# Kernel tuning notes

Measured on AMD Instinct MI355X. Metric: run time of the kernel, lower is better.

## Reference

```python
"""One hybrid decoder layer: adaLN-modulated pre-RMSNorm, a single combined input projection feeding two parallel causal token mixers
(gated DeltaNet with short conv, chunked; forgetting attention with QK-norm, swept in 128-query blocks), each widened with a SiLU gate
path and projected to D_MODEL, merged by per-channel sigmoid branch gates, one output projection, adaLN-gated residual.

Inputs:  x (BATCH, SEQ, D_MODEL) float32, c (BATCH, D_MODEL) float32, plus parameters.
Output:  (BATCH, SEQ, D_MODEL).
"""
import jax, jax.numpy as jnp
from jax import lax
import numpy as np

D_MODEL = 1024
BATCH = 8
SEQ = 8192
DEPTH = 1

HEAD_DIM = 128
N_HEADS_GDN = 4
N_HEADS_FOX = 4
W_GDN = N_HEADS_GDN * HEAD_DIM
W_FOX = N_HEADS_FOX * HEAD_DIM
CONV_WIDTH = 4
CHUNK = 64
Q_BLOCK = 128
EPS = 1e-6
SPLITS = (W_GDN, W_GDN, W_GDN, N_HEADS_GDN, N_HEADS_GDN, W_GDN,
          W_FOX, W_FOX, W_FOX, N_HEADS_FOX, W_FOX,
          D_MODEL, D_MODEL)
D_IN = 4 * W_GDN + 2 * N_HEADS_GDN + 4 * W_FOX + N_HEADS_FOX + 2 * D_MODEL


def rmsnorm(x, g):
    xf = x.astype(jnp.float32)
    y = xf * lax.rsqrt(jnp.mean(xf * xf, axis=-1, keepdims=True) + EPS)
    return (y * g.astype(jnp.float32)).astype(x.dtype)


def l2norm(x):
    xf = x.astype(jnp.float32)
    return xf * lax.rsqrt(jnp.sum(xf * xf, axis=-1, keepdims=True) + EPS)


def causal_conv_silu(u, w):
    K = w.shape[0]
    T = u.shape[1]
    up = jnp.pad(u, ((0, 0), (K - 1, 0), (0, 0)))
    y = sum(up[:, i:i + T] * w[i] for i in range(K))
    return jax.nn.silu(y)


def gated_delta_rule(q, k, v, g, beta):
    '''Chunked gated delta rule. q,k (B,T,H,Dk) l2-normalised, v (B,T,H,Dv), g (B,T,H) log-decay <= 0, beta (B,T,H).
    State S (Dk,Dv): S_t = a_t (I - b_t k_t k_t^T) S_{t-1} + b_t k_t v_t^T, o_t = S_t^T q_t. Returns (B,T,H,Dv) float32.'''
    B, T, H, Dk = q.shape
    Dv = v.shape[-1]
    N = T // CHUNK
    f32 = jnp.float32
    q = q.astype(f32) * (Dk ** -0.5)

    def to_chunks(a):
        a = a.astype(f32).reshape((B, N, CHUNK, H) + a.shape[3:])
        return jnp.swapaxes(a, 2, 3)

    qc, kc, vc = to_chunks(q), to_chunks(k), to_chunks(v)
    gc, bc = to_chunks(g), to_chunks(beta)
    g_cum = jnp.cumsum(gc, axis=-1)
    idx = jnp.arange(CHUNK)
    causal = idx[:, None] >= idx[None, :]
    strict = idx[:, None] > idx[None, :]
    diff = g_cum[..., :, None] - g_cum[..., None, :]
    decay = jnp.where(causal, jnp.exp(jnp.where(causal, diff, 0.0)), 0.0)
    k_beta = kc * bc[..., None]
    v_beta = vc * bc[..., None]
    L = jnp.where(strict, jnp.einsum('bnhcd,bnhsd->bnhcs', k_beta, kc) * decay, 0.0)
    eye = jnp.eye(CHUNK, dtype=f32)
    Tm = lax.linalg.triangular_solve(eye + L, jnp.broadcast_to(eye, L.shape), left_side=True, lower=True)
    u = jnp.einsum('bnhcs,bnhse->bnhce', Tm, v_beta)
    w = jnp.einsum('bnhcs,bnhsd->bnhcd', Tm, k_beta * jnp.exp(g_cum)[..., None])
    qk = jnp.einsum('bnhcd,bnhsd->bnhcs', qc, kc) * decay

    def step(S, inp):
        q_i, k_i, u_i, w_i, qk_i, g_i = inp
        v_new = u_i - jnp.einsum('bhcd,bhde->bhce', w_i, S)
        o = jnp.einsum('bhcd,bhde->bhce', q_i * jnp.exp(g_i)[..., None], S) + jnp.einsum('bhcs,bhse->bhce', qk_i, v_new)
        g_last = g_i[..., -1]
        S = S * jnp.exp(g_last)[..., None, None] + jnp.einsum(
            'bhcd,bhce->bhde', k_i * jnp.exp(g_last[..., None] - g_i)[..., None], v_new)
        return S, o

    xs = tuple(jnp.moveaxis(a, 1, 0) for a in (qc, kc, u, w, qk, g_cum))
    S0 = jnp.zeros((B, H, Dk, Dv), f32)
    _, o = lax.scan(step, S0, xs)
    return o.transpose(1, 0, 3, 2, 4).reshape(B, T, H, Dv)


def forgetting_attention(q, k, v, log_f):
    '''Causal softmax attention with logit[t,s] = q_t.k_s/sqrt(D) + C[t] - C[s], C = cumsum(log f).
    q,k,v (B,T,H,D), log_f (B,T,H) float32. Swept over 128-query blocks. Returns (B,T,H,D).'''
    B, T, H, D = q.shape
    nb = T // Q_BLOCK
    cT = jnp.cumsum(log_f, axis=1).transpose(0, 2, 1)
    qb = q.reshape(B, nb, Q_BLOCK, H, D).transpose(1, 0, 2, 3, 4)
    cb = cT.reshape(B, H, nb, Q_BLOCK).transpose(2, 0, 1, 3)
    kpos = jnp.arange(T)
    scale = D ** -0.5

    def block(args):
        q_i, c_i, i = args
        s = jnp.einsum('bqhd,bkhd->bhqk', q_i, k).astype(jnp.float32) * scale
        s = s + c_i[..., :, None] - cT[:, :, None, :]
        qpos = i * Q_BLOCK + jnp.arange(Q_BLOCK)
        s = jnp.where(qpos[:, None] >= kpos[None, :], s, -jnp.inf)
        p = jax.nn.softmax(s, axis=-1)
        return jnp.einsum('bhqk,bkhd->bqhd', p.astype(v.dtype), v)

    o = lax.map(block, (qb, cb, jnp.arange(nb)))
    return o.transpose(1, 0, 2, 3, 4).reshape(B, T, H, D)


def setup_inputs(seed: int = 0) -> dict:
    key = jax.random.key(seed)
    ks = jax.random.split(key, 18)
    D = D_MODEL
    nrm = jax.random.normal
    x = nrm(ks[0], (BATCH, SEQ, D), jnp.float32)
    c = nrm(ks[1], (BATCH, D), jnp.float32)
    w_ada = 0.1 * nrm(ks[2], (D, 3 * D), jnp.float32) * D ** -0.5
    b_ada = 0.02 * nrm(ks[3], (3 * D,), jnp.float32)
    g_norm = 1.0 + 0.05 * nrm(ks[4], (D,), jnp.float32)
    w_in = nrm(ks[5], (D, D_IN), jnp.float32) * D ** -0.5
    conv_w = nrm(ks[6], (CONV_WIDTH, 3 * W_GDN), jnp.float32) * CONV_WIDTH ** -0.5
    A_log = jnp.log(jax.random.uniform(ks[7], (N_HEADS_GDN,), jnp.float32, 1.0, 16.0))
    dt = jnp.exp(jax.random.uniform(ks[8], (N_HEADS_GDN,), jnp.float32, np.log(1e-3), np.log(1e-1)))
    dt_bias = dt + jnp.log(-jnp.expm1(-dt))
    g_gdn_out = 1.0 + 0.05 * nrm(ks[9], (HEAD_DIM,), jnp.float32)
    g_q_fox = 1.0 + 0.05 * nrm(ks[10], (HEAD_DIM,), jnp.float32)
    g_k_fox = 1.0 + 0.05 * nrm(ks[11], (HEAD_DIM,), jnp.float32)
    b_f = jax.random.uniform(ks[12], (N_HEADS_FOX,), jnp.float32, 1.0, 5.0)
    w_o_gdn = nrm(ks[13], (W_GDN, D), jnp.float32) * W_GDN ** -0.5
    w_o_fox = nrm(ks[14], (W_FOX, D), jnp.float32) * W_FOX ** -0.5
    w_out = nrm(ks[15], (D, D), jnp.float32) * D ** -0.5
    return {'x': x, 'c': c, 'w_ada': w_ada, 'b_ada': b_ada, 'g_norm': g_norm, 'w_in': w_in,
            'conv_w': conv_w, 'A_log': A_log, 'dt_bias': dt_bias, 'g_gdn_out': g_gdn_out,
            'g_q_fox': g_q_fox, 'g_k_fox': g_k_fox, 'b_f': b_f, 'w_o_gdn': w_o_gdn,
            'w_o_fox': w_o_fox, 'w_out': w_out}


def reference(x, c, w_ada, b_ada, g_norm, w_in, conv_w, A_log, dt_bias, g_gdn_out,
              g_q_fox, g_k_fox, b_f, w_o_gdn, w_o_fox, w_out):
    B, T, _ = x.shape
    f32 = jnp.float32
    split_idx = np.cumsum(SPLITS)[:-1].tolist()
    for _layer in range(DEPTH):
        mod = (c @ w_ada + b_ada)[:, None, :]
        shift, scale, gate = jnp.split(mod, 3, axis=-1)
        h = rmsnorm(x, g_norm) * (1.0 + scale) + shift
        proj = h @ w_in
        (qa, ka, va, a_a, b_a, za, qf, kf, vf, f_f, zf, ga, gf) = jnp.split(proj, split_idx, axis=-1)

        qkv = causal_conv_silu(jnp.concatenate([qa, ka, va], axis=-1), conv_w)
        qa, ka, va = jnp.split(qkv, 3, axis=-1)
        qa = l2norm(qa.reshape(B, T, N_HEADS_GDN, HEAD_DIM))
        ka = l2norm(ka.reshape(B, T, N_HEADS_GDN, HEAD_DIM))
        va = va.reshape(B, T, N_HEADS_GDN, HEAD_DIM)
        g_dec = -jnp.exp(A_log.astype(f32)) * jax.nn.softplus(a_a.astype(f32) + dt_bias.astype(f32))
        beta = jax.nn.sigmoid(b_a.astype(f32))
        o_a = gated_delta_rule(qa, ka, va, g_dec, beta).astype(x.dtype)
        o_a = rmsnorm(o_a, g_gdn_out) * jax.nn.silu(za.reshape(B, T, N_HEADS_GDN, HEAD_DIM))
        y_a = o_a.reshape(B, T, W_GDN) @ w_o_gdn

        qf = rmsnorm(qf.reshape(B, T, N_HEADS_FOX, HEAD_DIM), g_q_fox)
        kf = rmsnorm(kf.reshape(B, T, N_HEADS_FOX, HEAD_DIM), g_k_fox)
        vf = vf.reshape(B, T, N_HEADS_FOX, HEAD_DIM)
        log_f = jax.nn.log_sigmoid(f_f.astype(f32) + b_f.astype(f32))
        o_f = forgetting_attention(qf, kf, vf, log_f)
        o_f = o_f * jax.nn.silu(zf.reshape(B, T, N_HEADS_FOX, HEAD_DIM))
        y_f = o_f.reshape(B, T, W_FOX) @ w_o_fox

        merged = jax.nn.sigmoid(ga) * y_a + jax.nn.sigmoid(gf) * y_f
        x = x + gate * (merged @ w_out)
    return x
```

## Files before the change

### kernel.hip

```cpp
#include <hip/hip_runtime.h>
#include <hip/hip_bf16.h>
#include <hip/hip_cooperative_groups.h>
#include <cstdio>
#include <cstdint>
namespace cg = cooperative_groups;
#ifndef REPEAT_PH
#define REPEAT_PH -1
#endif
#ifndef PH_MASK
#define PH_MASK 127
#endif

constexpr int NBATCH = 8, SEQ = 8192, DM = 1024, MTOK = NBATCH * SEQ, NHEAD = 4, HDIM = 128;
constexpr int DIN = 6156, NPROJ = 6144;
constexpr size_t WS_CTRL = 0;
constexpr size_t WS_MOD = 4096;
constexpr size_t WS_WSMALL = WS_MOD + (size_t)NBATCH * 3072 * 4;
constexpr size_t WS_WIN_T = WS_WSMALL + 12 * 1024 * 4;
constexpr size_t WS_WO2_T = WS_WIN_T + (size_t)NPROJ * 1024 * 2;
constexpr size_t WS_WOUT2_T = WS_WO2_T + (size_t)2048 * 512 * 2;
constexpr size_t WS_GDEC = WS_WOUT2_T + (size_t)1024 * 2048 * 2;
constexpr size_t WS_BETA = WS_GDEC + (size_t)MTOK * 16;
constexpr size_t WS_LOGF = WS_BETA + (size_t)MTOK * 16;
constexpr size_t WS_KBIAS = WS_LOGF + (size_t)MTOK * 16;
constexpr size_t WS_HB = WS_KBIAS + (size_t)MTOK * 16;
constexpr size_t WS_GQKV = WS_HB + (size_t)MTOK * 1024 * 2;
constexpr size_t WS_FQKV = WS_GQKV + (size_t)MTOK * 1536 * 2;
constexpr size_t WS_ZG = WS_FQKV + (size_t)3 * MTOK * 512 * 2;
constexpr size_t WS_PREPB = WS_ZG + (size_t)MTOK * 3072 * 2;
constexpr size_t WS_END = WS_PREPB + (size_t)4096 * 8704;
static_assert(WS_WIN_T % 256 == 0 && WS_HB % 256 == 0 && WS_ZG % 256 == 0, "align");

struct Params {
    const float* x; const float* c; const float* w_ada; const float* b_ada; const float* g_norm; const float* w_in;
    const float* conv_w; const float* A_log; const float* dt_bias; const float* g_gdn_out; const float* g_q_fox; const float* g_k_fox;
    const float* b_f; const float* w_o_gdn; const float* w_o_fox; const float* w_out;
    float* out; unsigned char* ws;
};

__device__ __forceinline__ float bf2f(unsigned short u) { return __uint_as_float((unsigned)u << 16); }
typedef __bf16 bf16v2_t __attribute__((ext_vector_type(2)));
typedef float f32v2_t __attribute__((ext_vector_type(2)));
__device__ __forceinline__ unsigned pk_bf16(float lo, float hi) { unsigned r; asm volatile("v_cvt_pk_bf16_f32 %0, %1, %2" : "=v"(r) : "v"(lo), "v"(hi)); return r; }
__device__ __forceinline__ unsigned pk_bf16c(float lo, float hi) { const bf16v2_t r = __builtin_convertvector((f32v2_t){lo, hi}, bf16v2_t); return __builtin_bit_cast(unsigned, r); }
__device__ __forceinline__ float sigmoidf_(float v) { return 1.f / (1.f + __expf(-v)); }
__device__ __forceinline__ float siluf_(float v) { return v / (1.f + __expf(-v)); }
__device__ __forceinline__ float softplusf_(float v) { return fmaxf(v, 0.f) + log1pf(__expf(-fabsf(v))); }
#define WG_BARRIER() do { asm volatile("s_waitcnt vmcnt(0) lgkmcnt(0)" ::: "memory"); __builtin_amdgcn_s_barrier(); asm volatile("" ::: "memory"); } while (0)

namespace pg8 {
#define PG8_LAS __attribute__((address_space(3)))
typedef unsigned short bf16_t;
typedef short bf16x8 __attribute__((ext_vector_type(8)));
typedef float f32x4 __attribute__((ext_vector_type(4)));
typedef unsigned u32x4 __attribute__((ext_vector_type(4)));
constexpr int BM = 256, BK = 64, HALF = 128, HTB = HALF * BK * 2  , STAGE_BYTES = 8 * HTB, NXCD = 8, WGM = 8;

__host__ __device__ __forceinline__ int lds_byte(int r, int c) { const int st = (r >> 4) * 2 + (c >> 5), rr = r & 15, cc = c & 31, ob = rr * 64 + cc * 2; return st * 1024 + (ob ^ (((ob >> 9) & 1) << 5)); }
__host__ __device__ __forceinline__ void stage_rc(int b, int& R, int& C) { const int st = b / 1024, sb = b % 1024, swz = sb ^ (((sb >> 9) & 1) << 5); R = (st >> 1) * 16 + swz / 64; C = (st & 1) * 32 + (swz % 64) / 2; }
__host__ __device__ __forceinline__ int perm32(int rho) { const int n = rho >> 4, i = rho & 15; return 8 * (i >> 2) + 4 * n + (i & 3); }

struct Unit { int pm, pn; };
struct Gemm { const bf16_t* A; const bf16_t* Bt; int M, N, K, lda, ldb; };
// ... 323 lines not shown
#pragma unroll
        for (int r = 0; r < 16; ++r) { p0[r] = NEG; p1[r] = NEG; } return; }
    { const char* bb = K_lds + 2 * SHM_K + NW * 64 * 4 + KB * 256 + hi * 16;
      const f32x4 b0 = *(const f32x4*)(bb), b1 = *(const f32x4*)(bb + 32), b2 = *(const f32x4*)(bb + 64), b3 = *(const f32x4*)(bb + 96);
      const f32x4 c0 = *(const f32x4*)(bb + 128), c1 = *(const f32x4*)(bb + 160), c2 = *(const f32x4*)(bb + 192), c3 = *(const f32x4*)(bb + 224);
      p0 = (f32x16){b0[0], b0[1], b0[2], b0[3], b1[0], b1[1], b1[2], b1[3], b2[0], b2[1], b2[2], b2[3], b3[0], b3[1], b3[2], b3[3]};
      p1 = (f32x16){c0[0], c0[1], c0[2], c0[3], c1[0], c1[1], c1[2], c1[3], c2[0], c2[1], c2[2], c2[3], c3[0], c3[1], c3[2], c3[3]}; }
    const char* kb[4];
#pragma unroll
    for (int dd = 0; dd < 4; ++dd) kb[dd] = K_lds + KB * SHM_K + KSWZ(r32, (dd * 16 + hi * 8) * 2);
#pragma unroll
    for (int d0 = 0; d0 < 8; ++d0) { const char* a = kb[d0 & 3] + (d0 >> 2) * 128;
        bf16x8 b0 = *reinterpret_cast<const bf16x8*>(a);
        bf16x8 b1 = *reinterpret_cast<const bf16x8*>(a + 32 * 256);
        p0 = __builtin_amdgcn_mfma_f32_32x32x16_bf16(b0, qr[d0], p0, 0, 0, 0);
        p1 = __builtin_amdgcn_mfma_f32_32x32x16_bf16(b1, qr[d0], p1, 0, 0, 0); }
}
template <int VB, bool SK>
__device__ __forceinline__ void pv_tile(f32x16* o, int vb0, bf16x8 pa0, bf16x8 pa1, bf16x8 pa2, bf16x8 pa3, bool act) {
    if (SK && !act) return;
#define TRRD(dst, off) asm volatile("ds_read_b64_tr_b16 %0, %1 offset:%2" : "=&v"(dst) : "v"(vb0), "i"(off) : "memory")
#define PV_D0(d0) do { s16x4 l0, l1, l2, l3, h0, h1, h2, h3; constexpr int b_ = VB * SHM_V + v_rd_off(d0, 0, 0);     \
        TRRD(l0, b_); TRRD(h0, b_ + 2048); TRRD(l1, b_ + 4096); TRRD(h1, b_ + 6144); TRRD(l2, b_ + 8192); TRRD(h2, b_ + 10240); TRRD(l3, b_ + 12288); TRRD(h3, b_ + 14336); \
        asm volatile("s_waitcnt lgkmcnt(0)" ::: "memory"); SBAR();                 \
        o[d0] = __builtin_amdgcn_mfma_f32_32x32x16_bf16(pa0, (bf16x8){l0[0], l0[1], l0[2], l0[3], h0[0], h0[1], h0[2], h0[3]}, o[d0], 0, 0, 0);   \
        o[d0] = __builtin_amdgcn_mfma_f32_32x32x16_bf16(pa1, (bf16x8){l1[0], l1[1], l1[2], l1[3], h1[0], h1[1], h1[2], h1[3]}, o[d0], 0, 0, 0);   \
        o[d0] = __builtin_amdgcn_mfma_f32_32x32x16_bf16(pa2, (bf16x8){l2[0], l2[1], l2[2], l2[3], h2[0], h2[1], h2[2], h2[3]}, o[d0], 0, 0, 0);   \
        o[d0] = __builtin_amdgcn_mfma_f32_32x32x16_bf16(pa3, (bf16x8){l3[0], l3[1], l3[2], l3[3], h3[0], h3[1], h3[2], h3[3]}, o[d0], 0, 0, 0); } while (0)
    PV_D0(0); PV_D0(1); PV_D0(2); PV_D0(3);
#undef PV_D0
#undef TRRD
}

template <class TIn, class TOut> struct BlockRef { const TIn* Q; const TIn* K; const TIn* V; TOut* O; const float* KB; const unsigned short* Z; int P0; };
template <class TIn> struct Seam {
    bf16x8 qr[8];
    bf16x8 st_v0, st_v1, st_k0, st_k1; float st_b; f32x4 sf0, sf1, sf2, sf3;
    f32x4 tq[16];
};
__device__ __forceinline__ int swa_jlo(int P0, int W) { const int lowk = P0 - W + 1; return lowk > 0 ? lowk / KVBLK : 0; }
#define ROW(p, k0, rr) ((p) + (size_t)((k0) + (rr)) * D + sc)
#define VMW() asm volatile("s_waitcnt vmcnt(0)" ::: "memory")
#define VMWN(n) asm volatile("s_waitcnt vmcnt(%0)" :: "i"(n) : "memory")
#define SLOAD_H(Kp, Vp, Bp, k0) do { S.st_v0 = load8<TIn>(ROW(Vp, k0, sr)); S.st_v1 = load8<TIn>(ROW(Vp, k0, 32 + sr)); S.st_b = (Bp)[(k0) + (r32 | (hi << 5))]; \
                         S.st_k0 = load8<TIn>(ROW(Kp, k0, sr)); S.st_k1 = load8<TIn>(ROW(Kp, k0, 32 + sr)); } while (0)
#define SWRITE_HK(bf) do { *(bf16x8*)(K_lds + (bf) * SHM_K + kws) = S.st_k0; *(bf16x8*)(K_lds + (bf) * SHM_K + kws + 32 * 256) = S.st_k1; if (wid == 0) *(float*)(K_lds + 2 * SHM_K + NW * 64 * 4 + (bf) * 256 + (r32 | (hi << 5)) * 4) = S.st_b; } while (0)
#define SWRITE_HV(bf) do { *(bf16x8*)(V_lds + (bf) * SHM_V + vst0) = S.st_v0; *(bf16x8*)(V_lds + (bf) * SHM_V + vst1) = S.st_v1; } while (0)
#define SWRITE_H(bf) do { SWRITE_HV(bf); SWRITE_HK(bf); } while (0)
#define SLOAD_F(p, k0) do { S.sf0 = *(const f32x4*)ROW(p, k0, sr); S.sf1 = *(const f32x4*)(ROW(p, k0, sr) + 4);                \
                            S.sf2 = *(const f32x4*)ROW(p, k0, 32 + sr); S.sf3 = *(const f32x4*)(ROW(p, k0, 32 + sr) + 4); } while (0)
#define SWRITE_KF(bf) do { *(bf16x8*)(K_lds + (bf) * SHM_K + kws) = pack8(S.sf0, S.sf1); *(bf16x8*)(K_lds + (bf) * SHM_K + kws + 32 * 256) = pack8(S.sf2, S.sf3); } while (0)
#define SWRITE_VF(bf) do { *(bf16x8*)(V_lds + (bf) * SHM_V + vst0) = pack8(S.sf0, S.sf1); *(bf16x8*)(V_lds + (bf) * SHM_V + vst1) = pack8(S.sf2, S.sf3); } while (0)
template <class TIn, class TOut>
__device__ __forceinline__ void causal_swa_prime(const BlockRef<TIn, TOut>& cur, int W, char* lds, Seam<TIn>& S) {
    constexpr bool F32 = same_t<TIn, float>::v;
    const int tid = threadIdx.x, wid = __builtin_amdgcn_readfirstlane(tid >> 6), lane = tid & 63, r32 = lane & 31, hi = lane >> 5;
    const int sr = tid >> 4, sc = (tid & 15) * 8, kws = KSWZ(sr, sc * 2); char* K_lds = lds + 2 * SHM_V;
    const int kb0 = swa_jlo(cur.P0, W) * KVBLK;
    for (int d0 = 0; d0 < 8; ++d0) S.qr[d0] = load8<TIn>(cur.Q + (size_t)(wid * QBLK + r32) * D + d0 * 16 + hi * 8);
    if constexpr (F32) { SLOAD_F((const float*)cur.K, kb0); VMW(); SWRITE_KF(0); SBAR(); SLOAD_F((const float*)cur.V, kb0); }
    else { SLOAD_H(cur.K, cur.V, cur.KB, kb0); VMW(); SWRITE_HK(0); }
    __syncthreads();
}
template <class TIn, class TOut>
__device__ __forceinline__ void causal_swa_block(const BlockRef<TIn, TOut>& cur, const BlockRef<TIn, TOut>& nxt, int skv, int W, char* lds, Seam<TIn>& S) {
    constexpr bool F32 = same_t<TIn, float>::v;
    const int tid = threadIdx.x, wid = __builtin_amdgcn_readfirstlane(tid >> 6), lane = tid & 63, r32 = lane & 31, hi = lane >> 5;
    const int j_lo = swa_jlo(cur.P0, W);
    int j_hi = (cur.P0 + QB - 1) / KVBLK + 1; if (j_hi > skv / KVBLK) j_hi = skv / KVBLK;
    const int NT = j_hi - j_lo;
    const int kbn = swa_jlo(nxt.P0, W) * KVBLK;
    const int qlo = cur.P0 + wid * QBLK, qm = qlo + r32 - 4 * hi;
    char* V_lds = lds; char* K_lds = lds + 2 * SHM_V;
    float* ws = (float*)(lds + 2 * SHM_V + 2 * SHM_K) + wid * 64; float* li_l = ws, * al_l = ws + 32;
    float m_reg = -1e30f, l_reg = 0; f32x16 o[4] = {};
    const int sr = tid >> 4, sc = (tid & 15) * 8, vst0 = v_st(sr, sc), vst1 = v_st(32 + sr, sc), kws = KSWZ(sr, sc * 2);
    const int vb0 = (int)(uintptr_t)V_lds + v_rd_base(lane);
    const TIn* Kh = cur.K; const TIn* Vh = cur.V; const float* Bh = cur.KB;
#define RESC(a) do { if (__any((a) < 1.f)) { if (hi == 0) al_l[r32] = (a); asm volatile("s_waitcnt lgkmcnt(0)" ::: "memory");              \
                     for (int d_ = 0; d_ < 4; ++d_) for (int r = 0; r < 16; ++r) o[d_][r] *= al_l[crow(r, hi)]; } } while (0)
#define KBASE(t) ((j_lo + (t)) * KVBLK)
#define ACT(t) (KBASE(t) <= qlo + QBLK - 1 && KBASE(t) + KVBLK - 1 >= qlo - W + 1)
#define MASKT(P0_, P1_, t) do { const int kb_ = KBASE(t); if ((!SK || ACT(t)) && (kb_ + KVBLK - 1 > qlo || kb_ <= qlo + QBLK - 1 - W)) mask_tile(P0_, P1_, qm - kb_, (unsigned)W); } while (0)
    constexpr int NQL = F32 ? 16 : 8;
    constexpr bool SK = WSKIP && !F32;
#define SEAM_K0() do { VMWN(NQL); if constexpr (F32) { SWRITE_KF(0); SBAR(); SLOAD_F((const float*)nxt.V, kbn); } else { SWRITE_HK(0); } SBAR(); } while (0)
    f32x16 pA0, pA1, pB0, pB1; float mnA, mnB, alA, alB; bf16x8 pa0, pa1, pa2, pa3;
    if constexpr (F32) { VMW(); SWRITE_VF(0); SBAR(); } else { SWRITE_HV(0); SBAR(); }
    if (NT > 1) { if constexpr (F32) SLOAD_F((const float*)Kh, KBASE(1)); else SLOAD_H(Kh, Vh, Bh, KBASE(1)); }
    SBAR(); qkt<0, SK>(pA0, pA1, K_lds, r32, hi, S.qr, ACT(0));
    if constexpr (F32) { if (NT > 1) { VMW(); SWRITE_KF(1); SBAR(); SLOAD_F((const float*)Vh, KBASE(1)); } }
    MASKT(pA0, pA1, 0); partialSM(pA0, pA1, m_reg, mnA, alA);
    if (NT > 1) { VMW(); if constexpr (F32) { SWRITE_VF(1); SBAR(); if (NT > 2) SLOAD_F((const float*)Kh, KBASE(2)); } else SWRITE_H(1); }
    __syncthreads();
#define HALF_STEP(PX0, PX1, mnX, alX, PY0, PY1, alY, t, KB, VB, SB) do {                                                      \
        SBAR(); qkt<KB, SK>(PX0, PX1, K_lds, r32, hi, S.qr, ACT(t));                                             \
        finishSM(PY0, PY1, alY, l_reg, pa0, pa1, pa2, pa3); SBAR();                                                           \
        if ((t) + 1 < NT) { if constexpr (F32) { VMW(); SWRITE_KF(SB); SBAR(); SLOAD_F((const float*)Vh, KBASE((t) + 1)); }  \
                            else { SLOAD_H(Kh, Vh, Bh, KBASE((t) + 1)); } SBAR(); }                                               \
        pv_tile<VB, SK>(o, vb0, pa0, pa1, pa2, pa3, ACT((t) - 1)); MASKT(PX0, PX1, (t)); partialSM(PX0, PX1, m_reg, mnX, alX);                                        \
        __syncthreads();                                                                                                      \
        if ((t) + 1 < NT) { VMW(); if constexpr (F32) { SWRITE_VF(SB); SBAR(); if ((t) + 2 < NT) SLOAD_F((const float*)Kh, KBASE((t) + 2)); } \
                            else { SWRITE_H(SB); } }                                                                          \
        RESC(alX); __syncthreads(); } while (0)
// ... 161 lines not shown
#pragma unroll
                for (int i = 0; i < 4; ++i) { const float4 wv = *(const float4*)(Wsm + j * 1024 + i * 256 + lane * 4);
                    da += xa[i].x * wv.x + xa[i].y * wv.y + xa[i].z * wv.z + xa[i].w * wv.w; db += xb[i].x * wv.x + xb[i].y * wv.y + xb[i].z * wv.z + xb[i].w * wv.w; }
                float v = up ? db : da; const float snd = up ? da : db; v += __shfl_xor(snd, 32);
#pragma unroll
                for (int o = 16; o >= 1; o >>= 1) v += __shfl_xor(v, o);
                if (l5 == j) mine = v; }
            if (l5 < 12 && (up == 0 || hasb)) {
                const float t = mine + gbias, u = l5 < 4 ? t : -t;
                const float sp = fmaxf(u, 0.f) + __logf(1.f + __expf(-fabsf(u)));
                gdst[(size_t)(r + up) * 4] = l5 < 4 ? gA * sp : (l5 < 8 ? __expf(-sp) : -sp); }
        }
    }
    __syncthreads();
}

__device__ void phase_cumsum(const Params& p, unsigned char* lds) {
    if (blockIdx.x >= 32) return;
    const int tid = threadIdx.x, lane = tid & 63, w = tid >> 6, bh = blockIdx.x, b = bh >> 2, h = bh & 3;
    float* L = (float*)lds;
    const float* LOGF = (const float*)(p.ws + WS_LOGF); float* KB = (float*)(p.ws + WS_KBIAS) + (size_t)bh * SEQ;
    float v[16]; float s = 0.f;
#pragma unroll
    for (int i = 0; i < 16; ++i) { s += LOGF[((size_t)b * SEQ + tid * 16 + i) * 4 + h]; v[i] = s; }
    float incl = s;
#pragma unroll
    for (int o = 1; o < 64; o <<= 1) { const float t = __shfl_up(incl, o); if (lane >= o) incl += t; }
    if (lane == 63) L[w] = incl;
    __syncthreads();
    float pre = incl - s;
    for (int ww = 0; ww < w; ++ww) pre += L[ww];
#pragma unroll
    for (int i = 0; i < 16; ++i) KB[tid * 16 + i] = -(pre + v[i]) * 11.313708498984761f;
    __syncthreads();
}

typedef float f32x2 __attribute__((ext_vector_type(2)));
__device__ void gdn_stage_chunk(const Params& p, float* Q, float* K, float* V, float* GA, float* GB, int b, int h, int t0) {
    const int tid = threadIdx.x; const int s = tid >> 3, dg = tid & 7;
    const unsigned short* GQKV = (const unsigned short*)(p.ws + WS_GQKV);
#pragma unroll 1
    for (int part = 0; part < 3; ++part) {
        const int ch0 = part * 512 + h * 128 + dg * 16;
        float a[16];
#pragma unroll
        for (int c = 0; c < 16; ++c) a[c] = 0.f;
#pragma unroll
        for (int i = 0; i < 4; ++i) { const int tt = t0 + s - 3 + i;
            if (tt >= 0) { const uint4 u0 = *(const uint4*)(GQKV + ((size_t)b * SEQ + tt) * 1536 + ch0), u1 = *(const uint4*)(GQKV + ((size_t)b * SEQ + tt) * 1536 + ch0 + 8);
                const unsigned uu[8] = {u0.x, u0.y, u0.z, u0.w, u1.x, u1.y, u1.z, u1.w};
                const float* wp = p.conv_w + i * 1536 + ch0;
#pragma unroll
                for (int q = 0; q < 8; ++q) { a[2 * q] += wp[2 * q] * __uint_as_float(uu[q] << 16); a[2 * q + 1] += wp[2 * q + 1] * __uint_as_float(uu[q] & 0xffff0000u); } } }
        float ss = 0.f;
#pragma unroll
        for (int c = 0; c < 16; ++c) { a[c] = siluf_(a[c]); ss += a[c] * a[c]; }
        float* dst = V;
        if (part < 2) { ss += __shfl_xor(ss, 1); ss += __shfl_xor(ss, 2); ss += __shfl_xor(ss, 4);
            float r = 1.0f / sqrtf(ss + 1e-6f); if (part == 0) r *= 0.08838834764831845f;
#pragma unroll
            for (int c = 0; c < 16; ++c) a[c] *= r;
            dst = part == 0 ? Q : K; }
#pragma unroll
        for (int c = 0; c < 16; c += 4) *(float4*)(dst + s * 128 + dg * 16 + c) = make_float4(a[c], a[c + 1], a[c + 2], a[c + 3]);
    }
    if (tid < 64) { GA[tid] = __expf(((const float*)(p.ws + WS_GDEC))[((size_t)b * SEQ + t0 + tid) * 4 + h]); GB[tid] = ((const float*)(p.ws + WS_BETA))[((size_t)b * SEQ + t0 + tid) * 4 + h]; }
// ... 76 lines not shown
#define PREP_REP 0
#endif
namespace gdn2 {
typedef short bf16x8 __attribute__((ext_vector_type(8)));
typedef float f32x16 __attribute__((ext_vector_type(16)));
constexpr int RK = 272, RT_ = 144;
constexpr int O_QN = 0, O_KN = 17408, O_KT = 34816, O_VT = 53248, O_L = 71680, O_RT = 88064, O_TMU = 92160, O_TMW = 101376, O_QKM = 110592, O_ST = 119808, O_G = 154624, O_END = 155648;
constexpr int O_W = O_KN, O_VNT = O_VT, O_VNTD = O_L, O_OBUF = 0;
__device__ __forceinline__ int crow(int r, int hi) { return (r & 3) + 8 * (r >> 2) + 4 * hi; }
#define CRC(i) (((i) & 3) + 8 * ((i) >> 2))
__device__ __forceinline__ unsigned short f2bf(float v) { return (unsigned short)(pk_bf16c(v, 0.f) & 0xffffu); }
template <int KS> __device__ __forceinline__ f32x16 mm32(f32x16 acc, const unsigned char* A, int lda, const unsigned char* B, int ldb, int lane) {
    const int r = lane & 31, hi = lane >> 5;
    const unsigned char* ap = A + r * lda + hi * 16; const unsigned char* bp = B + r * ldb + hi * 16;
#pragma unroll
    for (int ks = 0; ks < KS; ++ks) { const bf16x8 a = *(const bf16x8*)(ap + ks * 32); const bf16x8 b = *(const bf16x8*)(bp + ks * 32); acc = __builtin_amdgcn_mfma_f32_32x32x16_bf16(a, b, acc, 0, 0, 0); }
    return acc;
}
struct RawRegs { uint4 r[8]; };
constexpr int O_RAW = 92160, RAWROW = 784, O_CW = 144896;
__device__ __forceinline__ void stage_load(const Params& p, RawRegs& R, int b, int h, int t0) {
    const int tid = threadIdx.x; const unsigned short* GQKV = (const unsigned short*)(p.ws + WS_GQKV);
#pragma unroll
    for (int j = 0; j < 4; ++j) { const int id = tid + 512 * j; const int r = id / 24, rem = id - r * 24, part = rem >> 3, dg = rem & 7; const int tt = t0 - 3 + r;
        if (id < 1608 && tt >= 0) { const unsigned short* src = GQKV + ((size_t)b * SEQ + tt) * 1536 + part * 512 + h * 128 + dg * 16; R.r[2 * j] = *(const uint4*)src; R.r[2 * j + 1] = *(const uint4*)(src + 8); }
        else { R.r[2 * j] = make_uint4(0u, 0u, 0u, 0u); R.r[2 * j + 1] = make_uint4(0u, 0u, 0u, 0u); } }
}
__device__ __forceinline__ void stage_store_raw(unsigned char* lds, const RawRegs& R) {
    const int tid = threadIdx.x;
#pragma unroll
    for (int j = 0; j < 4; ++j) { const int id = tid + 512 * j; if (id < 1608) { const int r_ = id / 24, rem_ = id - r_ * 24; unsigned char* d_ = lds + O_RAW + r_ * RAWROW + rem_ * 32; *(uint4*)d_ = R.r[2 * j]; *(uint4*)(d_ + 16) = R.r[2 * j + 1]; } }
}
__device__ void stage_compute(const Params& p, unsigned char* lds, int b, int h, int t0) {
    const int tid = threadIdx.x; const int s = tid & 63, dg = __builtin_amdgcn_readfirstlane(tid >> 6);
    float* red = (float*)(lds + O_RT);
    float aq[16], ak[16];
#pragma unroll
    for (int part = 2; part >= 0; --part) {
        float a[16];
#pragma unroll
        for (int c = 0; c < 16; ++c) a[c] = 0.f;
#pragma unroll
        for (int i = 0; i < 4; ++i) { const unsigned char* rp = lds + O_RAW + (s + i) * RAWROW + (part * 8 + dg) * 32;
            const uint4 u0 = *(const uint4*)rp, u1 = *(const uint4*)(rp + 16);
            const unsigned uu[8] = {u0.x, u0.y, u0.z, u0.w, u1.x, u1.y, u1.z, u1.w};
            const float* wp = (const float*)(lds + O_CW) + (part * 4 + i) * 128 + dg * 16;
            float wv[16];
#pragma unroll
            for (int q = 0; q < 4; ++q) { const float4 t4 = *(const float4*)(wp + 4 * q); wv[4 * q] = t4.x; wv[4 * q + 1] = t4.y; wv[4 * q + 2] = t4.z; wv[4 * q + 3] = t4.w; }
#pragma unroll
            for (int q = 0; q < 8; ++q) { a[2 * q] += wv[2 * q] * __uint_as_float(uu[q] << 16); a[2 * q + 1] += wv[2 * q + 1] * __uint_as_float(uu[q] & 0xffff0000u); } }
        float ss = 0.f;
#pragma unroll
        for (int c = 0; c < 16; ++c) { a[c] = a[c] * __builtin_amdgcn_rcpf(1.f + __builtin_amdgcn_exp2f(-1.4426950408889634f * a[c])); ss += a[c] * a[c]; }
        if (part == 2) { unsigned char* dt = lds + O_VT + (dg * 16) * RT_ + s * 2;
#pragma unroll
            for (int c = 0; c < 16; ++c) *(unsigned short*)(dt + c * RT_) = f2bf(a[c]); }
        else { red[(part * 8 + dg) * 64 + s] = ss;
#pragma unroll
            for (int c = 0; c < 16; ++c) { if (part == 1) ak[c] = a[c]; else aq[c] = a[c]; } }
    }
    __syncthreads();
    { float sq = 0.f, sk = 0.f;
#pragma unroll
      for (int d = 0; d < 8; ++d) { sq += red[d * 64 + s]; sk += red[(8 + d) * 64 + s]; }
      const float rq = __builtin_amdgcn_rsqf(sq + 1e-6f) * 0.08838834764831845f, rk = __builtin_amdgcn_rsqf(sk + 1e-6f);
#pragma unroll
      for (int c = 0; c < 16; ++c) { aq[c] *= rq; ak[c] *= rk; }
      unsigned char* dq = lds + O_QN + s * RK + dg * 32; unsigned char* dk = lds + O_KN + s * RK + dg * 32;
      *(uint4*)dq = make_uint4(pk_bf16c(aq[0], aq[1]), pk_bf16c(aq[2], aq[3]), pk_bf16c(aq[4], aq[5]), pk_bf16c(aq[6], aq[7]));
      *(uint4*)(dq + 16) = make_uint4(pk_bf16c(aq[8], aq[9]), pk_bf16c(aq[10], aq[11]), pk_bf16c(aq[12], aq[13]), pk_bf16c(aq[14], aq[15]));
      *(uint4*)dk = make_uint4(pk_bf16c(ak[0], ak[1]), pk_bf16c(ak[2], ak[3]), pk_bf16c(ak[4], ak[5]), pk_bf16c(ak[6], ak[7]));
      *(uint4*)(dk + 16) = make_uint4(pk_bf16c(ak[8], ak[9]), pk_bf16c(ak[10], ak[11]), pk_bf16c(ak[12], ak[13]), pk_bf16c(ak[14], ak[15]));
      unsigned char* dt = lds + O_KT + (dg * 16) * RT_ + s * 2;
#pragma unroll
      for (int c = 0; c < 16; ++c) *(unsigned short*)(dt + c * RT_) = f2bf(ak[c]); }
    if (tid < 64) { float* G = (float*)(lds + O_G);
        float g = ((const float*)(p.ws + WS_GDEC))[((size_t)b * SEQ + t0 + tid) * 4 + h];
#pragma unroll
        for (int o = 1; o < 64; o <<= 1) { const float t = __shfl_up(g, o); if (tid >= o) g += t; }
        const float gl = __shfl(g, 63);
        G[tid] = g; G[64 + tid] = ((const float*)(p.ws + WS_BETA))[((size_t)b * SEQ + t0 + tid) * 4 + h]; G[128 + tid] = __expf(g); G[192 + tid] = __expf(gl - g); }
}
__device__ __forceinline__ unsigned char* prepA(const Params& p, int bh, int ch) { return (unsigned char*)p.out + (size_t)(bh * 128 + ch) * 65536; }
__device__ __forceinline__ unsigned char* prepB(const Params& p, int bh, int ch) { return p.ws + WS_PREPB + (size_t)(bh * 128 + ch) * 8704; }
__device__ void prep_unit(const Params& p, unsigned char* lds, int bh, int ch, RawRegs& R, bool has_next, int bh_n, int ch_n) {
    const int tid = threadIdx.x, lane = tid & 63, w = tid >> 6, hi = lane >> 5, l31 = lane & 31, b = bh >> 2, h = bh & 3;
    float* Lf = (float*)(lds + O_L); float* RTm = (float*)(lds + O_RT); const float* GC = (const float*)(lds + O_G); const float* BE = GC + 64; const float* EG = GC + 128;
    const int t0 = ch * 64;
    unsigned char* ga = prepA(p, bh, ch); unsigned char* gb = prepB(p, bh, ch);
    __syncthreads();
    stage_store_raw(lds, R);
    if (has_next) stage_load(p, R, bh_n >> 2, bh_n & 3, ch_n * 64);
    __syncthreads();
    stage_compute(p, lds, b, h, t0);
    __syncthreads();
    if (PREP_REP & 1) { stage_compute(p, lds, b, h, t0); __syncthreads(); }
#pragma unroll
    for (int i = 0; i < 2; ++i) { const int pc = tid + i * 512;
        *(uint4*)(ga + 32768 + pc * 16) = *(const uint4*)(lds + O_QN + (pc >> 4) * RK + (pc & 15) * 16);
        *(uint4*)(ga + 49152 + pc * 16) = *(const uint4*)(lds + O_KT + (pc >> 3) * RT_ + (pc & 7) * 16); }
    if (tid < 32) *(uint4*)(gb + 8192 + tid * 16) = *(const uint4*)(lds + O_G + 512 + tid * 16);
#pragma unroll 1
    for (int rep2 = 0; rep2 < ((PREP_REP & 16) ? 2 : 1); ++rep2) {
#pragma unroll 1
    for (int rep = 0; rep < ((PREP_REP & 2) ? 2 : 1); ++rep) {
    { const int tr = (w >> 1) & 1, tc = w & 1; const bool isQ = w >= 4;
      f32x16 acc;
#pragma unroll
// ... 144 lines not shown
        for (int j = 0; j < 2; ++j) Sacc[j] = mm32<4>(Sacc[j], lds + O_VNTD + (w >> 1) * 32 * RT_, RT_, lds + O_KT + ((w & 1) * 2 + j) * 32 * RT_, RT_, lane);
        __syncthreads();
#pragma unroll
        for (int j = 0; j < 2; ++j) { unsigned char* sb_ = lds + O_ST + ((w >> 1) * 32 + 4 * hi) * RK + (((w & 1) * 2 + j) * 32 + l31) * 2;
#pragma unroll
            for (int i = 0; i < 16; ++i) *(unsigned short*)(sb_ + CRC(i) * RK) = f2bf(Sacc[j][i]); }
        { unsigned char* ob_ = lds + O_OB2 + ((w >> 2) * 32 + 4 * hi) * RK + ((w & 3) * 32 + l31) * 2;
#pragma unroll
          for (int i = 0; i < 16; ++i) *(unsigned short*)(ob_ + CRC(i) * RK) = f2bf(oacc[i]); }
        zp0 = zc0; zp1 = zc1;
        if (ch + 1 < SEQ / 64) { SCAN_FILL(); if (ch + 2 < SEQ / 64) SCAN_LOAD(ch + 2); }
        __syncthreads();
    }
    scan_epilogue(p, lds, b, h, (SEQ / 64 - 1) * 64, zp0, zp1, gg);
    __syncthreads();
#undef SCAN_LOAD
#undef SCAN_FILL
}
}

__device__ __forceinline__ void attn_phase(const Params& p, unsigned char* lds8, int rep) {
    using namespace fox;
    typedef BlockRef<bf16, bf16> Ref;
    char* lds = (char*)lds8;
    volatile int* slot = (volatile int*)(lds + SLOT_OFF);
    unsigned* ctr = (unsigned*)(p.ws + WS_CTRL) + rep;
    const int total = NBATCH * NHEAD * (SEQ / QB);
    const bf16* FQ = (const bf16*)(p.ws + WS_FQKV); const bf16* FK = FQ + (size_t)MTOK * 512; const bf16* FV = FK + (size_t)MTOK * 512;
    auto mkref = [&](int L) { Ref r; const int qb = (SEQ / QB - 1) - (L >> 5), bh = L & 31, b = bh >> 2, h = bh & 3;
        r.Q = FQ + ((size_t)bh * SEQ + (size_t)qb * QB) * D; r.K = FK + (size_t)bh * SEQ * D; r.V = FV + (size_t)bh * SEQ * D;
        r.KB = (const float*)(p.ws + WS_KBIAS) + (size_t)bh * SEQ;
        r.O = (bf16*)(p.ws + WS_HB) + ((size_t)b * SEQ + (size_t)qb * QB) * OSTR + 512 + h * 128;
        r.Z = (const unsigned short*)(p.ws + WS_ZG) + ((size_t)b * SEQ + (size_t)qb * QB) * ZSTR + 512 + h * 128;
        r.P0 = qb * QB; return r; };
    int it = 0;
    __syncthreads();
    if (threadIdx.x == 0) slot[0] = (int)atomicAdd(ctr, 1u);
    __syncthreads();
    int L = __builtin_amdgcn_readfirstlane(slot[0]);
    if (L >= total) return;
    Ref cur = mkref(L);
    Seam<bf16> S;
    causal_swa_prime<bf16, bf16>(cur, 1 << 20, lds, S);
    for (;;) {
        ++it;
        if (threadIdx.x == 0) slot[it & 1] = (int)atomicAdd(ctr, 1u);
        __syncthreads();
        const int Ln = __builtin_amdgcn_readfirstlane(slot[it & 1]);
        const bool last = Ln >= total;
        const Ref nxt = last ? cur : mkref(Ln);
        causal_swa_block<bf16, bf16>(cur, nxt, SEQ, 1 << 20, lds, S);
        if (last) break;
        cur = nxt;
    }
    __syncthreads();
}

__device__ __forceinline__ void run_p2(const Params& p, unsigned char* lds) {
    phase_cumsum(p, lds);
    __syncthreads();
    pg8::Gemm g{(const pg8::bf16_t*)(p.ws + WS_HB), (const pg8::bf16_t*)(p.ws + WS_WIN_T), MTOK, NPROJ, 1024, 1024, 1024};
    pg8::StaticOrder S; S.init(MTOK, NPROJ, gridDim.x, blockIdx.x);
    pg8::EpiProj E{(pg8::bf16_t*)(p.ws + WS_GQKV), (pg8::bf16_t*)(p.ws + WS_FQKV), (pg8::bf16_t*)(p.ws + WS_ZG), p.g_q_fox, p.g_k_fox, (PG8_LAS float*)((PG8_LAS unsigned char*)lds + GEMM_X_OFF)};
    pg8::gemm_phase<pg8::EpiProj, pg8::StaticOrder, true, true>((PG8_LAS unsigned char*)lds, g, S, E);
}
__device__ __forceinline__ void run_p3a(const Params& p, unsigned char* lds) {
    { const int h0 = blockIdx.x & 3; float* cw = (float*)(lds + gdn2::O_CW);
// ... 92 lines not shown
```

Measured before the change: 2.654 ms.

## Skip negligible-decay KV blocks in forgetting attention; use shuffle reductions in GDN prep

A preprocessing pass computes a conservative lower KV-block bound for each forgetting-attention query block. It bounds |q·k| using the QK-norm gain maxima and finds where the cumulative forget decay exceeds a threshold at which exp underflows in fp32. Blocks below that bound are skipped, so the causal sweep covers only the effective window instead of the whole prefix, at the cost of a small per-bh pass and a dependence on the correctness of the bound. The GDN chunk staging is also remapped to 8 threads per row, so the q/k L2 norms are reduced with xor-shuffles rather than an LDS reduction plus barrier.

```diff
diff --git a/kernel.hip b/kernel.hip
--- a/kernel.hip
+++ b/kernel.hip
@@ -28,7 +28,8 @@
 constexpr size_t WS_FQKV = WS_GQKV + (size_t)MTOK * 1536 * 2;
 constexpr size_t WS_ZG = WS_FQKV + (size_t)3 * MTOK * 512 * 2;
 constexpr size_t WS_PREPB = WS_ZG + (size_t)MTOK * 3072 * 2;
-constexpr size_t WS_END = WS_PREPB + (size_t)4096 * 8704;
+constexpr size_t WS_JLO = WS_PREPB + (size_t)4096 * 8704;
+constexpr size_t WS_END = WS_JLO + 4096;
 static_assert(WS_WIN_T % 256 == 0 && WS_HB % 256 == 0 && WS_ZG % 256 == 0, "align");
 
 struct Params {
@@ -418,7 +419,7 @@
 #undef TRRD
 }
 
-template <class TIn, class TOut> struct BlockRef { const TIn* Q; const TIn* K; const TIn* V; TOut* O; const float* KB; const unsigned short* Z; int P0; };
+template <class TIn, class TOut> struct BlockRef { const TIn* Q; const TIn* K; const TIn* V; TOut* O; const float* KB; const unsigned short* Z; int P0; int JLO; };
 template <class TIn> struct Seam {
     bf16x8 qr[8];
     bf16x8 st_v0, st_v1, st_k0, st_k1; float st_b; f32x4 sf0, sf1, sf2, sf3;
@@ -442,7 +443,7 @@
     constexpr bool F32 = same_t<TIn, float>::v;
     const int tid = threadIdx.x, wid = __builtin_amdgcn_readfirstlane(tid >> 6), lane = tid & 63, r32 = lane & 31, hi = lane >> 5;
     const int sr = tid >> 4, sc = (tid & 15) * 8, kws = KSWZ(sr, sc * 2); char* K_lds = lds + 2 * SHM_V;
-    const int kb0 = swa_jlo(cur.P0, W) * KVBLK;
+    const int kb0 = cur.JLO * KVBLK;
     for (int d0 = 0; d0 < 8; ++d0) S.qr[d0] = load8<TIn>(cur.Q + (size_t)(wid * QBLK + r32) * D + d0 * 16 + hi * 8);
     if constexpr (F32) { SLOAD_F((const float*)cur.K, kb0); VMW(); SWRITE_KF(0); SBAR(); SLOAD_F((const float*)cur.V, kb0); }
     else { SLOAD_H(cur.K, cur.V, cur.KB, kb0); VMW(); SWRITE_HK(0); }
@@ -452,10 +453,10 @@
 __device__ __forceinline__ void causal_swa_block(const BlockRef<TIn, TOut>& cur, const BlockRef<TIn, TOut>& nxt, int skv, int W, char* lds, Seam<TIn>& S) {
     constexpr bool F32 = same_t<TIn, float>::v;
     const int tid = threadIdx.x, wid = __builtin_amdgcn_readfirstlane(tid >> 6), lane = tid & 63, r32 = lane & 31, hi = lane >> 5;
-    const int j_lo = swa_jlo(cur.P0, W);
+    const int j_lo = cur.JLO;
     int j_hi = (cur.P0 + QB - 1) / KVBLK + 1; if (j_hi > skv / KVBLK) j_hi = skv / KVBLK;
     const int NT = j_hi - j_lo;
-    const int kbn = swa_jlo(nxt.P0, W) * KVBLK;
+    const int kbn = nxt.JLO * KVBLK;
     const int qlo = cur.P0 + wid * QBLK, qm = qlo + r32 - 4 * hi;
     char* V_lds = lds; char* K_lds = lds + 2 * SHM_V;
     float* ws = (float*)(lds + 2 * SHM_V + 2 * SHM_K) + wid * 64; float* li_l = ws, * al_l = ws + 32;
@@ -683,6 +684,17 @@
     for (int ww = 0; ww < w; ++ww) pre += L[ww];
 #pragma unroll
     for (int i = 0; i < 16; ++i) KB[tid * 16 + i] = -(pre + v[i]) * 11.313708498984761f;
+    float* kbEnd = L + 16; float* kbStart = L + 16 + 128; float* gm = L + 16 + 128 + 32;
+    if ((tid & 3) == 3) kbEnd[tid >> 2] = -(pre + v[15]) * 11.313708498984761f;
+    if ((tid & 15) == 0) kbStart[tid >> 4] = -(pre + v[0]) * 11.313708498984761f;
+    if (tid < 128) { gm[tid] = fabsf(p.g_q_fox[tid]); gm[128 + tid] = fabsf(p.g_k_fox[tid]); }
+    __syncthreads();
+    if (tid < 32) { float gq = 0.f, gk = 0.f;
+        for (int i = 0; i < 128; ++i) { gq = fmaxf(gq, gm[i]); gk = fmaxf(gk, gm[128 + i]); }
+        const float M = 11.5f * gq * gk, thrK = 11.313708498984761f * (111.0f + 2.0f * M);
+        const int qb = tid; const float ks = kbStart[qb]; int j = 0;
+        while (j < 4 * qb && ks - kbEnd[j] > thrK) ++j;
+        ((int*)(p.ws + WS_JLO))[bh * 32 + qb] = j; }
     __syncthreads();
 }
 
@@ -825,11 +837,10 @@
     for (int j = 0; j < 4; ++j) { const int id = tid + 512 * j; if (id < 1608) { const int r_ = id / 24, rem_ = id - r_ * 24; unsigned char* d_ = lds + O_RAW + r_ * RAWROW + rem_ * 32; *(uint4*)d_ = R.r[2 * j]; *(uint4*)(d_ + 16) = R.r[2 * j + 1]; } }
 }
 __device__ void stage_compute(const Params& p, unsigned char* lds, int b, int h, int t0) {
-    const int tid = threadIdx.x; const int s = tid & 63, dg = __builtin_amdgcn_readfirstlane(tid >> 6);
-    float* red = (float*)(lds + O_RT);
-    float aq[16], ak[16];
-#pragma unroll
-    for (int part = 2; part >= 0; --part) {
+    const int tid = threadIdx.x; const int s = tid >> 3, dg = tid & 7;
+#pragma unroll 1
+    for (int part = 0; part < 3; ++part) {
+        const int ch0 = part * 512 + h * 128 + dg * 16;
         float a[16];
 #pragma unroll
         for (int c = 0; c < 16; ++c) a[c] = 0.f;
@@ -846,28 +857,17 @@
         float ss = 0.f;
 #pragma unroll
         for (int c = 0; c < 16; ++c) { a[c] = a[c] * __builtin_amdgcn_rcpf(1.f + __builtin_amdgcn_exp2f(-1.4426950408889634f * a[c])); ss += a[c] * a[c]; }
-        if (part == 2) { unsigned char* dt = lds + O_VT + (dg * 16) * RT_ + s * 2;
+        if (part < 2) { ss += __shfl_xor(ss, 1); ss += __shfl_xor(ss, 2); ss += __shfl_xor(ss, 4);
+            float r = __builtin_amdgcn_rsqf(ss + 1e-6f); if (part == 0) r *= 0.08838834764831845f;
+#pragma unroll
+            for (int c = 0; c < 16; ++c) a[c] *= r; }
+        if (part < 2) { unsigned char* dst = lds + (part == 0 ? O_QN : O_KN) + s * RK + dg * 32;
+            *(uint4*)dst = make_uint4(pk_bf16c(a[0], a[1]), pk_bf16c(a[2], a[3]), pk_bf16c(a[4], a[5]), pk_bf16c(a[6], a[7]));
+            *(uint4*)(dst + 16) = make_uint4(pk_bf16c(a[8], a[9]), pk_bf16c(a[10], a[11]), pk_bf16c(a[12], a[13]), pk_bf16c(a[14], a[15])); }
+        if (part >= 1) { unsigned char* dt = lds + (part == 1 ? O_KT : O_VT) + (dg * 16) * RT_ + s * 2;
 #pragma unroll
             for (int c = 0; c < 16; ++c) *(unsigned short*)(dt + c * RT_) = f2bf(a[c]); }
-        else { red[(part * 8 + dg) * 64 + s] = ss;
-#pragma unroll
-            for (int c = 0; c < 16; ++c) { if (part == 1) ak[c] = a[c]; else aq[c] = a[c]; } }
-    }
-    __syncthreads();
-    { float sq = 0.f, sk = 0.f;
-#pragma unroll
-      for (int d = 0; d < 8; ++d) { sq += red[d * 64 + s]; sk += red[(8 + d) * 64 + s]; }
-      const float rq = __builtin_amdgcn_rsqf(sq + 1e-6f) * 0.08838834764831845f, rk = __builtin_amdgcn_rsqf(sk + 1e-6f);
-#pragma unroll
-      for (int c = 0; c < 16; ++c) { aq[c] *= rq; ak[c] *= rk; }
-      unsigned char* dq = lds + O_QN + s * RK + dg * 32; unsigned char* dk = lds + O_KN + s * RK + dg * 32;
-      *(uint4*)dq = make_uint4(pk_bf16c(aq[0], aq[1]), pk_bf16c(aq[2], aq[3]), pk_bf16c(aq[4], aq[5]), pk_bf16c(aq[6], aq[7]));
-      *(uint4*)(dq + 16) = make_uint4(pk_bf16c(aq[8], aq[9]), pk_bf16c(aq[10], aq[11]), pk_bf16c(aq[12], aq[13]), pk_bf16c(aq[14], aq[15]));
-      *(uint4*)dk = make_uint4(pk_bf16c(ak[0], ak[1]), pk_bf16c(ak[2], ak[3]), pk_bf16c(ak[4], ak[5]), pk_bf16c(ak[6], ak[7]));
-      *(uint4*)(dk + 16) = make_uint4(pk_bf16c(ak[8], ak[9]), pk_bf16c(ak[10], ak[11]), pk_bf16c(ak[12], ak[13]), pk_bf16c(ak[14], ak[15]));
-      unsigned char* dt = lds + O_KT + (dg * 16) * RT_ + s * 2;
-#pragma unroll
-      for (int c = 0; c < 16; ++c) *(unsigned short*)(dt + c * RT_) = f2bf(ak[c]); }
+    }
     if (tid < 64) { float* G = (float*)(lds + O_G);
         float g = ((const float*)(p.ws + WS_GDEC))[((size_t)b * SEQ + t0 + tid) * 4 + h];
 #pragma unroll
@@ -1078,7 +1078,7 @@
         r.KB = (const float*)(p.ws + WS_KBIAS) + (size_t)bh * SEQ;
         r.O = (bf16*)(p.ws + WS_HB) + ((size_t)b * SEQ + (size_t)qb * QB) * OSTR + 512 + h * 128;
         r.Z = (const unsigned short*)(p.ws + WS_ZG) + ((size_t)b * SEQ + (size_t)qb * QB) * ZSTR + 512 + h * 128;
-        r.P0 = qb * QB; return r; };
+        r.P0 = qb * QB; r.JLO = ((const int*)(p.ws + WS_JLO))[bh * 32 + qb]; return r; };
     int it = 0;
     __syncthreads();
     if (threadIdx.x == 0) slot[0] = (int)atomicAdd(ctr, 1u);
```

New measurement: 2.467 ms. -7.0%, faster.
